# Performance work log

Hardware: AMD Instinct MI355X
Metric: run time of the kernel (lower is better)

The kernel has to match this reference:

```python
import math
import jax
import jax.numpy as jnp
from jax import lax
import numpy as np


D_MODEL = 1024
BATCH = 2
SEQ = 16384
DEPTH = 2

GRID_W = 64
CTX_LEN = 256
BRANCH_W = D_MODEL // 2
N_BRANCH = 3
EPS = 1e-6
GLA_HEADS = 4
GLA_DV = BRANCH_W // GLA_HEADS
GLA_DK = GLA_DV // 2
GLA_KW = GLA_HEADS * GLA_DK
GLA_VW = GLA_HEADS * GLA_DV
GLA_RANK = 16
GLA_GATE_NORM = 16.0
GLA_CHUNK = 64
ATTN_HD = 64
ATTN_HEADS = BRANCH_W // ATTN_HD
ATTN_KV_HEADS = ATTN_HEADS // 4
ATTN_GROUP = ATTN_HEADS // ATTN_KV_HEADS
ATTN_QW = ATTN_HEADS * ATTN_HD
ATTN_KVW = ATTN_KV_HEADS * ATTN_HD
Q_BLOCK = 128
ROPE_THETA = 10000.0
HY_W = BRANCH_W
HY_ORDER = 2
HY_EMB = 33
HY_BANDS = (HY_EMB - 1) // 2
HY_FFN = 64
HY_SHORT = 3
HY_MOD_SHIFT = 0.05
HY_DECAY_SHORT_PCT = 0.3
HY_DECAY_LONG_PCT = 1.5
HY_DECAY_TARGET = 1e-2
N_FILT = 2 * HY_ORDER * HY_W
SPLITS = (GLA_KW, GLA_KW, GLA_VW, GLA_VW, GLA_RANK, GLA_RANK,
          ATTN_QW, ATTN_KVW, ATTN_KVW, ATTN_QW,
          (HY_ORDER + 1) * HY_W, HY_W,
          N_BRANCH * D_MODEL)
N_IN = sum(SPLITS)


def rms_norm(a):
    af = a.astype(jnp.float32)
    return (af * lax.rsqrt(jnp.mean(af * af, axis=-1, keepdims=True) + EPS)).astype(a.dtype)


def heads(a, n):
    return a.reshape(a.shape[:-1] + (n, a.shape[-1] // n))


def rev(a):
    return a[:, ::-1]


def split_proj(p):
    idx = [int(i) for i in np.cumsum(SPLITS)[:-1]]
    return jnp.split(p, idx, axis=-1)


def axial_rope_angles(L):
    t = jnp.arange(L)
    row = (t // GRID_W).astype(jnp.float32)
    col = (t % GRID_W).astype(jnp.float32)
    half = ATTN_HD // 2
    inv = ROPE_THETA ** (-jnp.arange(0, half, 2, dtype=jnp.float32) / half)
    return jnp.concatenate([row[:, None] * inv, col[:, None] * inv], axis=-1)


def apply_rope(a, ang):
    af = a.astype(jnp.float32).reshape(a.shape[:-1] + (ATTN_HD // 2, 2))
    cos = jnp.cos(ang)[None, :, None, :]
    sin = jnp.sin(ang)[None, :, None, :]
    a0, a1 = af[..., 0], af[..., 1]
    out = jnp.stack([a0 * cos - a1 * sin, a0 * sin + a1 * cos], axis=-1)
    return out.reshape(a.shape).astype(a.dtype)


def gla_decays(af, ab, wa_f, ba_f, wa_b, ba_b):
    gf = jax.nn.log_sigmoid((af @ wa_f + ba_f).astype(jnp.float32)) / GLA_GATE_NORM
    gb = jax.nn.log_sigmoid((ab @ wa_b + ba_b).astype(jnp.float32)) / GLA_GATE_NORM
    return heads(gf, GLA_HEADS), heads(gb, GLA_HEADS)


def gla_scan(q, k, v, g, s0):
    b_, L, H, _ = q.shape
    dv = v.shape[-1]
    nc = L // GLA_CHUNK

    def chunks(a):
        return a.reshape(b_, nc, GLA_CHUNK, H, a.shape[-1]).transpose(1, 0, 3, 2, 4)

    mask = jnp.tril(jnp.ones((GLA_CHUNK, GLA_CHUNK), dtype=bool))[:, :, None]

    def step(s, inp):
        qc, kc, vc, gc = inp
        bcum = jnp.cumsum(gc, axis=2)
        blast = bcum[:, :, -1:, :]
        diff = bcum[:, :, :, None, :] - bcum[:, :, None, :, :]
        decay = jnp.exp(jnp.where(mask, diff, -jnp.inf))
        att = jnp.einsum('bhid,bhjd,bhijd->bhij', qc, kc, decay)
        o = (jnp.einsum('bhij,bhjv->bhiv', att, vc)
             + jnp.einsum('bhid,bhdv->bhiv', qc * jnp.exp(bcum), s))
        s_new = (jnp.exp(blast[:, :, 0, :])[..., None] * s
                 + jnp.einsum('bhjd,bhjv->bhdv', kc * jnp.exp(blast - bcum), vc))
        return s_new, o

    s_fin, o = lax.scan(step, s0, (chunks(q), chunks(k), chunks(v), chunks(g)))
    o = o.transpose(1, 0, 3, 2, 4).reshape(b_, L, H, dv)
    return o, s_fin


def gla_final_state(k, v, g):
    bcum = jnp.cumsum(g, axis=1)
    w = jnp.exp(bcum[:, -1:] - bcum)
    return jnp.einsum('blhd,blhv->bhdv', k * w, v)


def gla_out(o, norm_w, z):
    o = rms_norm(o) * norm_w.astype(jnp.float32)
    return o.reshape(o.shape[:2] + (GLA_VW,)).astype(z.dtype) * jax.nn.silu(z)


def attend(qg, keys, vals):
    s = jnp.einsum('bqgrd,bkgd->bgrqk', qg, keys).astype(jnp.float32) * (ATTN_HD ** -0.5)
    p = jax.nn.softmax(s, axis=-1).astype(vals.dtype)
    return jnp.einsum('bgrqk,bkgd->bqgrd', p, vals)


def attn_latent(q, k, v, k_ctx, v_ctx):
    b_, L = q.shape[0], q.shape[1]
    nb = L // Q_BLOCK
    keys = jnp.concatenate([k, k_ctx], axis=1)
    vals = jnp.concatenate([v, v_ctx], axis=1)
    qb = q.reshape(b_, nb, Q_BLOCK, ATTN_KV_HEADS, ATTN_GROUP, ATTN_HD).transpose(1, 0, 2, 3, 4, 5)
    o = lax.map(lambda qblk: attend(qblk, keys, vals), qb)
    return o.transpose(1, 0, 2, 3, 4, 5).reshape(b_, L, ATTN_QW)


def qk_norm(a, gain):
    return rms_norm(a) * gain


def short_conv(u, w, bias):
    L = u.shape[1]
    pad = HY_SHORT // 2
    up = jnp.pad(u, ((0, 0), (pad, pad), (0, 0)))
    out = bias
    for i in range(HY_SHORT):
        out = out + up[:, i:i + L] * w[i]
    return out


def hyena_filters(L, f1_w, f1_b, f1_freq, f2_w, f2_b, f2_freq, f3_w):
    f32 = jnp.float32
    t = jnp.linspace(0.0, 1.0, L, dtype=f32)[:, None]
    w = 2.0 * math.pi * jnp.arange(L, dtype=f32)[:, None] / L
    fr = jnp.linspace(1e-4, HY_BANDS - 1, HY_BANDS, dtype=f32)[None]
    emb = jnp.concatenate([t, jnp.cos(fr * w), -jnp.sin(fr * w)], axis=-1)
    h = jnp.sin(f1_freq.astype(f32) * (emb @ f1_w.astype(f32) + f1_b.astype(f32)))
    h = jnp.sin(f2_freq.astype(f32) * (h @ f2_w.astype(f32) + f2_b.astype(f32)))
    h = h @ f3_w.astype(f32)
    deltas = jnp.abs(jnp.linspace(math.log(HY_DECAY_TARGET) / HY_DECAY_SHORT_PCT,
                                  math.log(HY_DECAY_TARGET) / HY_DECAY_LONG_PCT, N_FILT, dtype=f32))
    h = h * (jnp.exp(-t * deltas) + HY_MOD_SHIFT)
    h = h / jnp.sum(jnp.abs(h), axis=0, keepdims=True)
    return h.reshape(L, HY_ORDER, 2, HY_W)


def bidir_long_conv(z, hf, hb):
    L = z.shape[1]
    filt = jnp.concatenate([hf, jnp.zeros_like(hf[:1]), hb[:0:-1]], axis=0)
    ff = jnp.fft.rfft(filt, axis=0)
    zf = jnp.fft.rfft(z, n=2 * L, axis=1)
    return jnp.fft.irfft(zf * ff[None], n=2 * L, axis=1)[:, :L]


def hyena_mix(u, conv_w, conv_b, f1_w, f1_b, f1_freq, f2_w, f2_b, f2_freq, f3_w, skip):
    L = u.shape[1]
    u = short_conv(u, conv_w, conv_b)
    v, x1, x2 = jnp.split(u, HY_ORDER + 1, axis=-1)
    h = hyena_filters(L, f1_w, f1_b, f1_freq, f2_w, f2_b, f2_freq, f3_w)
    z = v.astype(jnp.float32)
    for o, gt in enumerate((x1, x2)):
        z = gt.astype(jnp.float32) * (bidir_long_conv(z, h[:, o, 0], h[:, o, 1])
                                      + skip[o].astype(jnp.float32) * z)
    return z.astype(u.dtype)


def merge_branches(y_gla, y_attn, y_hy, mg, w_g, w_a, w_h, w_o):
    m = jax.nn.sigmoid(mg.astype(jnp.float32)).astype(y_gla.dtype)
    m_g, m_a, m_h = jnp.split(m, N_BRANCH, axis=-1)
    y = m_g * (y_gla @ w_g) + m_a * (y_attn @ w_a) + m_h * (y_hy @ w_h)
    return y @ w_o


def setup_inputs(seed: int = 0) -> dict:
    key = jax.random.key(seed)
    ks = jax.random.split(key, 32)
    f32 = jnp.float32
    D = D_MODEL

    def nrm(k, shape, scale):
        return scale * jax.random.normal(k, shape, f32)

    return {
        'x': nrm(ks[0], (BATCH, SEQ, D), 1.0),
        'c': nrm(ks[1], (BATCH, D), 1.0),
        'ctx': nrm(ks[2], (BATCH, CTX_LEN, D), 1.0),
        'c_ctx': nrm(ks[3], (D,), 1.0),
        'w_ada': nrm(ks[4], (DEPTH, D, 3 * D), 0.5 * D ** -0.5),
        'b_ada': nrm(ks[5], (DEPTH, 3 * D), 0.02),
        'w_in': nrm(ks[6], (DEPTH, D, N_IN), D ** -0.5),
        'gla_wa_f': nrm(ks[7], (DEPTH, GLA_RANK, GLA_KW), GLA_RANK ** -0.5),
        'gla_ba_f': nrm(ks[8], (DEPTH, GLA_KW), 0.1),
        'gla_wa_b': nrm(ks[9], (DEPTH, GLA_RANK, GLA_KW), GLA_RANK ** -0.5),
        'gla_ba_b': nrm(ks[10], (DEPTH, GLA_KW), 0.1),
        'gla_norm': 1.0 + nrm(ks[11], (DEPTH, GLA_DV), 0.02),
        'attn_qnorm': 1.0 + nrm(ks[12], (DEPTH, ATTN_HD), 0.02),
        'attn_knorm': 1.0 + nrm(ks[13], (DEPTH, ATTN_HD), 0.02),
        'hy_conv_w': nrm(ks[14], (DEPTH, HY_SHORT, (HY_ORDER + 1) * HY_W), HY_SHORT ** -0.5),
        'hy_conv_b': nrm(ks[15], (DEPTH, (HY_ORDER + 1) * HY_W), 0.02),
        'hy_f1_w': nrm(ks[16], (DEPTH, HY_EMB, HY_FFN), HY_EMB ** -0.5),
        'hy_f1_b': nrm(ks[17], (DEPTH, HY_FFN), 0.1),
        'hy_f1_freq': 1.0 + nrm(ks[18], (DEPTH, HY_FFN), 0.02),
        'hy_f2_w': nrm(ks[19], (DEPTH, HY_FFN, HY_FFN), HY_FFN ** -0.5),
        'hy_f2_b': nrm(ks[20], (DEPTH, HY_FFN), 0.1),
        'hy_f2_freq': 1.0 + nrm(ks[21], (DEPTH, HY_FFN), 0.02),
        'hy_f3_w': nrm(ks[22], (DEPTH, HY_FFN, N_FILT), HY_FFN ** -0.5),
        'hy_skip': nrm(ks[23], (DEPTH, HY_ORDER, HY_W), 0.5),
        'w_br_gla': nrm(ks[24], (DEPTH, BRANCH_W, D), BRANCH_W ** -0.5),
        'w_br_attn': nrm(ks[25], (DEPTH, BRANCH_W, D), BRANCH_W ** -0.5),
        'w_br_hy': nrm(ks[26], (DEPTH, BRANCH_W, D), BRANCH_W ** -0.5),
        'w_out': nrm(ks[27], (DEPTH, D, D), D ** -0.5),
        'final_norm': 1.0 + nrm(ks[28], (D,), 0.02),
    }


def reference(x, c, ctx, c_ctx, w_ada, b_ada, w_in, gla_wa_f, gla_ba_f, gla_wa_b, gla_ba_b,
              gla_norm, attn_qnorm, attn_knorm, hy_conv_w, hy_conv_b, hy_f1_w, hy_f1_b,
              hy_f1_freq, hy_f2_w, hy_f2_b, hy_f2_freq, hy_f3_w, hy_skip, w_br_gla, w_br_attn,
              w_br_hy, w_out, final_norm):
    b_ = x.shape[0]
    L = x.shape[1]
    Lc = ctx.shape[1]
    ang = axial_rope_angles(L)
    s_lat = jax.nn.silu(c)
    s_ctx = jax.nn.silu(c_ctx)
    zero_state = jnp.zeros((b_, GLA_HEADS, GLA_DK, GLA_DV), jnp.float32)
    gla_scale = GLA_DK ** -0.5

    for l in range(DEPTH):
        need_ctx = l < DEPTH - 1
        shift, scale, gate = jnp.split(s_lat @ w_ada[l] + b_ada[l], 3, axis=-1)
        shift_c, scale_c, gate_c = jnp.split(s_ctx @ w_ada[l] + b_ada[l], 3, axis=-1)
# ... rest of the reference not shown
```

## Files before the change

kernel.hip:

```cpp
#include <hip/hip_runtime.h>
#include <hip/hip_cooperative_groups.h>
#include <cstdio>
namespace cg = cooperative_groups;

typedef unsigned short u16;
typedef __attribute__((ext_vector_type(8))) short bf16x8;
typedef __attribute__((ext_vector_type(16))) float f32x16;
typedef __attribute__((ext_vector_type(4))) unsigned u32x4;
typedef __attribute__((ext_vector_type(2))) unsigned u32x2;
#define DI __device__ __forceinline__
#define MFMA(a, b, c) __builtin_amdgcn_mfma_f32_32x32x16_bf16((a), (b), (c), 0, 0, 0)

#ifndef MULTI_LAUNCH
#define MULTI_LAUNCH 0
#endif

constexpr int D = 1024, NBATCH = 2, L = 16384, LC = 256, TB = L + LC, R = NBATCH * TB;
constexpr int NIN = 7968;
constexpr int NP = 2208;
constexpr int NCH = 2688;
constexpr int PC_GQ = 0, PC_GK = 256, PC_GZ = 512, PC_AF = 1024, PC_AQ = 1056, PC_AK = 1568, PC_AZ = 1696;
constexpr int CH_YU = 0, CH_YZ = 1536, CH_GV = 2048, CH_AV = 2560;
constexpr int NCK = 260;
constexpr float EPS = 1e-6f;
// ... 28 lines not shown
      *conv_w, *conv_b, *f1_w, *f1_b, *f1_freq, *f2_w, *f2_b, *f2_freq, *f3_w, *skip, *w_g, *w_a, *w_h, *w_o, *final_norm;
  float* out;
  char* ws;
  long long phase_lo, phase_hi;
};

typedef __attribute__((ext_vector_type(2))) float f32x2v;
typedef __attribute__((ext_vector_type(2))) __bf16 bf16x2v;
DI u16 f2bf(float x) { return __builtin_bit_cast(u16, (__bf16)x); }
DI float bf2f(u16 v) { return __uint_as_float(((unsigned)v) << 16); }
DI unsigned pack2(float a, float b) { f32x2v v = {a, b}; return __builtin_bit_cast(unsigned, __builtin_convertvector(v, bf16x2v)); }
DI float bflo(unsigned u) { return __uint_as_float(u << 16); }
DI float bfhi(unsigned u) { return __uint_as_float(u & 0xffff0000u); }
DI float silu_f(float x) { return x / (1.f + __expf(-x)); }
DI float wave_sum(float v) {
#pragma unroll
  for (int o = 32; o >= 1; o >>= 1) v += __shfl_xor(v, o);
  return v;
}
DI int crow(int reg, int h) { return (reg & 3) + 8 * (reg >> 2) + 4 * h; }
DI f32x16 zero16() { f32x16 z; for (int i = 0; i < 16; ++i) z[i] = 0.f; return z; }
DI bf16x8 pack8(const f32x16& x, int s) {
  u32x4 u;
  u.x = pack2(x[8 * s + 0], x[8 * s + 1]); u.y = pack2(x[8 * s + 2], x[8 * s + 3]);
  u.z = pack2(x[8 * s + 4], x[8 * s + 5]); u.w = pack2(x[8 * s + 6], x[8 * s + 7]);
  return __builtin_bit_cast(bf16x8, u);
}
DI bf16x8 ld2x64(const u16* p0, const u16* p1) {
  u32x2 a = *(const u32x2*)p0, b = *(const u32x2*)p1;
  u32x4 u; u.x = a.x; u.y = a.y; u.z = b.x; u.w = b.y;
  return __builtin_bit_cast(bf16x8, u);
}
DI float2 cmul(float2 a, float2 b) { return make_float2(a.x * b.x - a.y * b.y, a.x * b.y + a.y * b.x); }
DI float2 cadd(float2 a, float2 b) { return make_float2(a.x + b.x, a.y + b.y); }
DI float2 csub(float2 a, float2 b) { return make_float2(a.x - b.x, a.y - b.y); }

DI const float* xrow_in(const Params& p, int layer, int row) {
  int b = row / TB, tk = row - b * TB;
  if (tk < LC) return (layer == 0 ? p.ctx : (const float*)(p.ws + OFF_CTX1)) + (size_t)(b * LC + tk) * D;
  return (layer == 0 ? p.x : (const float*)p.out) + (size_t)(b * L + tk - LC) * D;
}
DI float* xrow_out(const Params& p, int row) {
  int b = row / TB, tk = row - b * TB;
  if (tk < LC) return (float*)(p.ws + OFF_CTX1) + (size_t)(b * LC + tk) * D;
  return p.out + (size_t)(b * L + tk - LC) * D;
}
DI const float* pk(const Params& p, int off) { return (const float*)(p.ws + OFF_PK) + off; }
DI int modvec_of(int row) { int b = row / TB, tk = row - b * TB; return tk < LC ? 2 : b; }

struct ALoadN {
  const u16* A; int lda;
  template <int BM> DI void fetch(u32x4 (&r)[BM / 64], int k0, int tid) const {
#pragma unroll
    for (int i = 0; i < BM / 64; ++i) { int q = tid + NT * i; r[i] = *(const u32x4*)(A + (size_t)(q >> 3) * lda + k0 + (q & 7) * 8); }
  }
  template <int BM> DI void commit(const u32x4 (&r)[BM / 64], u16* As, int tid) const {
#pragma unroll
    for (int i = 0; i < BM / 64; ++i) { int q = tid + NT * i; *(u32x4*)(As + (q >> 3) * LDT + (q & 7) * 8) = r[i]; }
  }
};
struct ALoadT {
  const u16* A; size_t chs;
  template <int BM> DI void fetch(u32x4 (&r)[BM / 64], int k0, int tid) const {
#pragma unroll
    for (int i = 0; i < 2; ++i) { int q = tid + NT * i; r[i] = *(const u32x4*)(A + (size_t)(k0 + (q >> 4)) * chs + (q & 15) * 8); }
  }
  template <int BM> DI void commit(const u32x4 (&r)[BM / 64], u16* As, int tid) const {
#pragma unroll
    for (int i = 0; i < 2; ++i) {
      int q = tid + NT * i; int ch = q >> 4, t0 = (q & 15) * 8;
      unsigned w[4] = {r[i].x, r[i].y, r[i].z, r[i].w};
#pragma unroll
      for (int e = 0; e < 4; ++e) { As[(t0 + 2 * e) * LDT + ch] = (u16)(w[e] & 0xffffu); As[(t0 + 2 * e + 1) * LDT + ch] = (u16)(w[e] >> 16); }
    }
  }
};

template <int BM, int KSU>
DI void gemm_compute(const u16* Ac, const u16* Bc, int wm, int wn, int r, int h, f32x16 (&acc)[BM / 128][2]) {
#pragma unroll KSU
  for (int ks = 0; ks < 4; ++ks) {
    bf16x8 a[BM / 128], b[2];
#pragma unroll
    for (int i = 0; i < BM / 128; ++i) a[i] = *(const bf16x8*)(Ac + (wm * (BM / 4) + i * 32 + r) * LDT + ks * 16 + h * 8);
#pragma unroll
    for (int j = 0; j < 2; ++j) b[j] = *(const bf16x8*)(Bc + (wn * 64 + j * 32 + r) * LDT + ks * 16 + h * 8);
#pragma unroll
    for (int i = 0; i < BM / 128; ++i)
#pragma unroll
      for (int j = 0; j < 2; ++j) acc[i][j] = MFMA(a[i], b[j], acc[i][j]);
  }
}
DI void fetch_b(u32x4 (&rb)[2], const u16* Bt, int ldb, int k0, int tid) {
#pragma unroll
  for (int i = 0; i < 2; ++i) { int q = tid + NT * i; rb[i] = *(const u32x4*)(Bt + (size_t)(q >> 3) * ldb + k0 + (q & 7) * 8); }
}
DI void commit_b(const u32x4 (&rb)[2], u16* Bs, int tid) {
#pragma unroll
  for (int i = 0; i < 2; ++i) { int q = tid + NT * i; *(u32x4*)(Bs + (q >> 3) * LDT + (q & 7) * 8) = rb[i]; }
}
template <int BM, class AL, int KSU = 4, int K = 1024>
DI void gemm_tile(const AL& al, const u16* __restrict__ Bt, int ldb, char* smem, f32x16 (&acc)[BM / 128][2]) {
  u16* As0 = (u16*)smem;
  u16* As1 = As0 + BM * LDT;
  u16* Bs0 = As0 + 2 * BM * LDT;
  u16* Bs1 = Bs0 + 128 * LDT;
  const int tid = threadIdx.x, lane = tid & 63, wid = tid >> 6, r = lane & 31, h = lane >> 5;
  const int wm = wid & 3, wn = wid >> 2;
  u32x4 ra0[BM / 64], rb0[2], ra1[BM / 64], rb1[2];
  constexpr int KT = K >> 6;
  al.template fetch<BM>(ra0, 0, tid); fetch_b(rb0, Bt, ldb, 0, tid); asm volatile("" ::: "memory");
  al.template fetch<BM>(ra1, 64, tid); fetch_b(rb1, Bt, ldb, 64, tid); asm volatile("" ::: "memory");
  __syncthreads();
  al.template commit<BM>(ra0, As0, tid); commit_b(rb0, Bs0, tid);
  __syncthreads();
  if (KT > 2) { al.template fetch<BM>(ra0, 128, tid); fetch_b(rb0, Bt, ldb, 128, tid); asm volatile("" ::: "memory"); }
#pragma unroll
  for (int kt = 0; kt < KT; kt += 2) {
    al.template commit<BM>(ra1, As1, tid); commit_b(rb1, Bs1, tid);
    asm volatile("" ::: "memory");
    if (kt + 3 < KT) { al.template fetch<BM>(ra1, (kt + 3) * 64, tid); fetch_b(rb1, Bt, ldb, (kt + 3) * 64, tid); asm volatile("" ::: "memory"); }
    gemm_compute<BM, KSU>(As0, Bs0, wm, wn, r, h, acc);
    __syncthreads();
    if (kt + 2 < KT) {
      al.template commit<BM>(ra0, As0, tid); commit_b(rb0, Bs0, tid);
      asm volatile("" ::: "memory");
    }
    if (kt + 4 < KT) { al.template fetch<BM>(ra0, (kt + 4) * 64, tid); fetch_b(rb0, Bt, ldb, (kt + 4) * 64, tid); asm volatile("" ::: "memory"); }
    gemm_compute<BM, KSU>(As1, Bs1, wm, wn, r, h, acc);
    __syncthreads();
  }
}

DI void phase0(const Params& p, char* smem) {
  const int tid = threadIdx.x, lane = tid & 63, wid = tid >> 6, bid = blockIdx.x, nb = gridDim.x;
  float* sm = (float*)smem;
  {
    float* PKW = (float*)(p.ws + OFF_PK);
    const int gt = bid * NT + tid, gn = nb * NT;
#define PKCP(src, off, cnt) for (int i = gt; i < (cnt); i += gn) PKW[(off) + i] = (src)[i];
    PKCP(p.wa_f, PK_WAF, 8192) PKCP(p.ba_f, PK_BAF, 512) PKCP(p.wa_b, PK_WAB, 8192) PKCP(p.ba_b, PK_BAB, 512)
    PKCP(p.gla_norm, PK_GN, 256) PKCP(p.qnorm, PK_QN, 128) PKCP(p.knorm, PK_KN, 128) PKCP(p.conv_w, PK_CW, 9216)
    PKCP(p.conv_b, PK_CB, 3072) PKCP(p.skip, PK_SK, 2048) PKCP(p.final_norm, PK_FN, 1024) PKCP(p.f3_w, PK_F3, 262144)
#undef PKCP
  }
  float* mod = (float*)(p.ws + OFF_MOD);
  for (int task = bid; task < 96; task += nb) {
    const int l = task / 48, cb = task % 48, col = cb * 64 + lane;
    const float* W = p.w_ada + (size_t)l * 1024 * 3072;
    float a0 = 0.f, a1 = 0.f, a2 = 0.f;
#pragma unroll 8
    for (int k = wid * 128; k < wid * 128 + 128; ++k) {
      float wv = W[(size_t)k * 3072 + col];
      a0 += silu_f(p.c[k]) * wv; a1 += silu_f(p.c[1024 + k]) * wv; a2 += silu_f(p.c_ctx[k]) * wv;
    }
    __syncthreads();
    sm[(wid * 3 + 0) * 64 + lane] = a0; sm[(wid * 3 + 1) * 64 + lane] = a1; sm[(wid * 3 + 2) * 64 + lane] = a2;
    __syncthreads();
    if (tid < 192) {
      int v = tid >> 6; float s = p.b_ada[l * 3072 + col];
      for (int w = 0; w < 8; ++w) s += sm[(w * 3 + v) * 64 + lane];
      mod[(l * 3 + v) * 3072 + col] = s;
    }
    __syncthreads();
  }
  for (int it = bid; it < (2 * TB) / 8; it += nb) {
    const int gr = it * 8 + wid, l = gr / TB, rr = gr - l * TB;
    const bool lat = rr < L; const int t = lat ? rr : rr - L; const int Lq = lat ? L : LC;
    float* em = sm + wid * 104; float* h1 = em + 40;
    __syncthreads();
    if (lane < 33) {
      float v;
      if (lane == 0) v = (float)t / (float)(Lq - 1);
      else {
        int bi = (lane - 1) & 15; float fr = 1e-4f + (float)bi * ((15.f - 1e-4f) / 15.f);
        float w = 6.283185307179586f * (float)t / (float)Lq;
        v = (lane <= 16) ? cosf(fr * w) : -sinf(fr * w);
      }
      em[lane] = v;
    }
    __syncthreads();
    {
      float a = p.f1_b[l * 64 + lane];
      for (int e = 0; e < 33; ++e) a += em[e] * p.f1_w[(l * 33 + e) * 64 + lane];
// ... 13 lines not shown
    constexpr int T_IN = 16 * 249, T_BR = 8 * 32, T_OUT = 16 * 32, T_LAYER = T_IN + 3 * T_BR + T_OUT;
    float* tile = sm;
    for (int task = bid; task < 2 * T_LAYER; task += nb) {
      const int l = task / T_LAYER; int tt = task - l * T_LAYER;
      const float* src; u16* dst; int K, N, kt, ntile;
      char* wt = p.ws + OFF_WT + (size_t)l * WT_LAYER;
      if (tt < T_IN) { src = p.w_in + (size_t)l * 1024 * NIN; dst = (u16*)wt; K = 1024; N = NIN; kt = tt / 249; ntile = tt % 249; }
      else if (tt < T_IN + 3 * T_BR) {
        tt -= T_IN; int br = tt / T_BR; tt -= br * T_BR;
        src = (br == 0 ? p.w_g : (br == 1 ? p.w_a : p.w_h)) + (size_t)l * 512 * 1024; dst = (u16*)(wt + WT_IN + br * WT_BR);
        K = 512; N = 1024; kt = tt / 32; ntile = tt % 32;
      } else { tt -= T_IN + 3 * T_BR; src = p.w_o + (size_t)l * 1024 * 1024; dst = (u16*)(wt + WT_IN + 3 * WT_BR); K = 1024; N = 1024; kt = tt / 32; ntile = tt % 32; }
      const int k0 = kt * 64, n0 = ntile * 32;
#pragma unroll
      for (int i = 0; i < 4; ++i) { int kk = (tid >> 5) + 16 * i, nn = tid & 31; tile[kk * 33 + nn] = src[(size_t)(k0 + kk) * N + n0 + nn]; }
      __syncthreads();
#pragma unroll
      for (int i = 0; i < 4; ++i) { int nn = (tid >> 6) + 8 * i, kk = tid & 63; dst[(size_t)(n0 + nn) * K + k0 + kk] = f2bf(tile[kk * 33 + nn]); }
      __syncthreads();
    }
  }
}

DI void phase_norm(const Params& p, int l) {
  const int tid = threadIdx.x, lane = tid & 63, wid = tid >> 6;
  const float* mod = (const float*)(p.ws + OFF_MOD);
  u16* H = (u16*)(p.ws + OFF_H);
  for (int row = blockIdx.x * 8 + wid; row < R; row += gridDim.x * 8) {
    const float* src = xrow_in(p, l, row);
    const float* mv = mod + (l * 3 + modvec_of(row)) * 3072;
    float4 xv[4]; float ss = 0.f;
#pragma unroll
    for (int i = 0; i < 4; ++i) { xv[i] = *(const float4*)(src + (i * 64 + lane) * 4); ss += xv[i].x * xv[i].x + xv[i].y * xv[i].y + xv[i].z * xv[i].z + xv[i].w * xv[i].w; }
    ss = wave_sum(ss);
    const float rs = rsqrtf(ss * (1.f / 1024.f) + EPS);
#pragma unroll
    for (int i = 0; i < 4; ++i) {
      const int col = (i * 64 + lane) * 4;
      float4 sh = *(const float4*)(mv + col), sc = *(const float4*)(mv + 1024 + col);
      u32x2 o;
      o.x = pack2(xv[i].x * rs * (1.f + sc.x) + sh.x, xv[i].y * rs * (1.f + sc.y) + sh.y);
      o.y = pack2(xv[i].z * rs * (1.f + sc.z) + sh.z, xv[i].w * rs * (1.f + sc.w) + sh.w);
      *(u32x2*)(H + (size_t)row * 1024 + col) = o;
    }
  }
}

DI void phase_proj(const Params& p, int l, char* smem) {
  const int tid = threadIdx.x, lane = tid & 63, wid = tid >> 6, r = lane & 31, h = lane >> 5, wm = wid & 3, wn = wid >> 2;
  const u16* H = (const u16*)(p.ws + OFF_H);
  const u16* WT = (const u16*)(p.ws + OFF_WT + (size_t)l * WT_LAYER);
  u16* P = (u16*)(p.ws + OFF_P);
  u16* CT = (u16*)(p.ws + OFF_CT);
  const int xcd = blockIdx.x & 7, nloc = gridDim.x >> 3;
  for (int q = blockIdx.x >> 3; q < 5 * 156; q += nloc) {
    const int g = q / 156, rem = q - g * 156, nt = rem >> 2, mt = (g * 4 + (rem & 3)) * 8 + xcd;
    if (mt >= 130) continue;
    const int m0 = mt * 256, n0 = nt * 128;
    f32x16 acc[2][2];
#pragma unroll
    for (int i = 0; i < 2; ++i) for (int j = 0; j < 2; ++j) acc[i][j] = zero16();
    ALoadN al{H + (size_t)m0 * 1024, 1024};
    gemm_tile<256, ALoadN, 4, 1024>(al, WT + (size_t)n0 * 1024, 1024, smem, acc);
    const int b = m0 / TB, tk0 = m0 - b * TB;
#pragma unroll
    for (int j = 0; j < 2; ++j) {
      const int cb = n0 + wn * 64 + j * 32;
      if (cb >= 4896) continue;
      bool chan; int cm;
      if (cb < 512) { chan = false; cm = cb; }
      else if (cb < 1024) { chan = true; cm = CH_GV + cb - 512; }
      else if (cb < 2208) { chan = false; cm = cb - 512; }
      else if (cb < 2336) { chan = true; cm = CH_AV + cb - 2208; }
      else if (cb < 2848) { chan = false; cm = cb - 640; }
      else { chan = true; cm = cb - 2848; }
#pragma unroll
      for (int i = 0; i < 2; ++i) {
        const int rbase = wm * 64 + i * 32;
        if (!chan) {
#pragma unroll
          for (int reg = 0; reg < 16; ++reg) P[(size_t)(m0 + rbase + crow(reg, h)) * NP + cm + r] = f2bf(acc[i][j][reg]);
        } else {
#pragma unroll
          for (int g = 0; g < 4; ++g) {
            u32x2 o; o.x = pack2(acc[i][j][4 * g], acc[i][j][4 * g + 1]); o.y = pack2(acc[i][j][4 * g + 2], acc[i][j][4 * g + 3]);
            *(u32x2*)(CT + ((size_t)(cm + r) * 2 + b) * TB + tk0 + rbase + 8 * g + 4 * h) = o;
          }
        }
      }
    }
  }
}

DI void attn_prep(const Params& p, int l, int dry) {
  const int tid = threadIdx.x, lane = tid & 63, wid = tid >> 6;
  u16* P = (u16*)(p.ws + OFF_P);
  const float gq = pk(p, PK_QN)[l * 64 + lane], gk = pk(p, PK_KN)[l * 64 + lane];
  for (int row = blockIdx.x * 8 + wid; row < R; row += gridDim.x * 8) {
    u16* Pr = P + (size_t)row * NP;
    const int b = row / TB, tk = row - b * TB;
    float cs = 1.f, sn = 0.f;
    if (tk >= LC) {
      const int t = tk - LC, pi = lane >> 1;
      const float pos = (pi < 16) ? (float)(t >> 6) : (float)(t & 63);
      const float inv = powf(10000.f, -(float)(2 * (pi & 15)) / 32.f);
      sincosf(pos * inv, &sn, &cs);
    }
#pragma unroll
    for (int hd = 0; hd < 10; ++hd) {
      const int col = (hd < 8) ? PC_AQ + hd * 64 + lane : PC_AK + (hd - 8) * 64 + lane;
      float v = bf2f(Pr[col]);
      const float ss = wave_sum(v * v);
      v = v * rsqrtf(ss * (1.f / 64.f) + EPS) * (hd < 8 ? gq : gk);
      const float pv = __shfl_xor(v, 1);
      float o = (lane & 1) ? (pv * sn + v * cs) : (v * cs - pv * sn);
      if (hd < 8) o *= 0.125f * 1.4426950408889634f;
      if (!dry) Pr[col] = f2bf(o);
    }
  }
}

DI void fft_fwd(float2* X, int tid) {
#pragma unroll 1
  for (int h2 = 4096; h2 >= 1; h2 >>= 2) {
    const float inv4 = 0.25f / (float)h2;
#pragma unroll 2
    for (int i = 0; i < 8; ++i) {
      const int g = tid + NT * i, jp = g & (h2 - 1), base = ((g - jp) << 2) + jp;
      float2 e0 = X[base], e1 = X[base + h2], e2 = X[base + 2 * h2], e3 = X[base + 3 * h2];
      const float fr = (float)jp * inv4;
      const float2 T1 = make_float2(__builtin_amdgcn_cosf(fr), -__builtin_amdgcn_sinf(fr));
      const float2 T2 = cmul(T1, T1);
      float2 a0 = cadd(e0, e2), a2 = cmul(csub(e0, e2), T1);
      float2 a1 = cadd(e1, e3), d13 = cmul(csub(e1, e3), T1);
      float2 a3 = make_float2(d13.y, -d13.x);
      X[base] = cadd(a0, a1); X[base + h2] = cmul(csub(a0, a1), T2);
      X[base + 2 * h2] = cadd(a2, a3); X[base + 3 * h2] = cmul(csub(a2, a3), T2);
    }
    __syncthreads();
  }
// ... 8 lines not shown
      float2 e0 = X[base], e1 = X[base + h1], e2 = X[base + 2 * h1], e3 = X[base + 3 * h1];
      const float fr = (float)jp * inv4;
      const float2 V = make_float2(__builtin_amdgcn_cosf(fr), __builtin_amdgcn_sinf(fr));
      const float2 Wc = cmul(V, V);
      float2 t1 = cmul(e1, Wc), t3 = cmul(e3, Wc);
      float2 a0 = cadd(e0, t1), a1 = csub(e0, t1), a2 = cadd(e2, t3), a3 = csub(e2, t3);
      float2 u2 = cmul(a2, V), u3 = cmul(a3, V);
      u3 = make_float2(-u3.y, u3.x);
      X[base] = cadd(a0, u2); X[base + 2 * h1] = csub(a0, u2);
      X[base + h1] = cadd(a1, u3); X[base + 3 * h1] = csub(a1, u3);
    }
    __syncthreads();
  }
}
DI float sconv_at(const u16* src, int t, int len, float w0, float w1, float w2, float bb) {
  float ym = t > 0 ? bf2f(src[t - 1]) : 0.f, y0 = bf2f(src[t]), yp = t < len - 1 ? bf2f(src[t + 1]) : 0.f;
  return bb + w0 * ym + w1 * y0 + w2 * yp;
}
DI float hy_delta(int col) {
  const float A0 = -4.605170185988091f / 0.3f, A1 = -4.605170185988091f / 1.5f;
  return fabsf(A0 + (A1 - A0) * ((float)col / 2047.f));
}

DI void hyena_latent_task(const Params& p, int l, int c, char* smem, int dry) {
  float2* X = (float2*)smem;
  float* red = (float*)(smem + 131072);
  const int tid = threadIdx.x, lane = tid & 63, wid = tid >> 6;
  u16* CT = (u16*)(p.ws + OFF_CT);
  float2* FE = (float2*)(p.ws + OFF_FS + (size_t)blockIdx.x * 262144);
  float2* FO = FE + 16384;
  const float* h2T = (const float*)(p.ws + OFF_H2T) + (size_t)l * 64 * L;
  const float* f3w = pk(p, PK_F3) + (size_t)l * 64 * 2048;
  const float* cw = pk(p, PK_CW) + (size_t)l * 3 * 1536;
  const float* cbv = pk(p, PK_CB) + (size_t)l * 1536;
  const float vw0 = cw[c], vw1 = cw[1536 + c], vw2 = cw[3072 + c], vbb = cbv[c];
  const u16* v0 = CT + ((size_t)(CH_YU + c) * 2 + 0) * TB + LC;
  const u16* v1 = CT + ((size_t)(CH_YU + c) * 2 + 1) * TB + LC;
  u16* z10 = CT + ((size_t)(CH_YU + 512 + c) * 2 + 0) * TB + LC;
  u16* z11 = CT + ((size_t)(CH_YU + 512 + c) * 2 + 1) * TB + LC;
#pragma unroll 1
  for (int o = 0; o < 2; ++o) {
    const int cf = o * 1024 + c, cbk = cf + 512;
    float sf = 0.f, sb = 0.f;
    __syncthreads();
#ifdef PROBE_FFT
    fft_fwd(X, tid); fft_inv(X, tid);
#endif
#pragma unroll 1
    for (int half = 0; half < 2; ++half) {
      float af[16], ab[16];
#pragma unroll
      for (int i = 0; i < 16; ++i) { af[i] = 0.f; ab[i] = 0.f; }
#pragma unroll 1
      for (int j = 0; j < 64; ++j) {
        const float wf = f3w[j * 2048 + cf], wb = f3w[j * 2048 + cbk];
        const float* hrow = h2T + (size_t)j * L + tid + half * 16 * NT;
#pragma unroll
        for (int i = 0; i < 16; ++i) { const float hv = hrow[NT * i]; af[i] += hv * wf; ab[i] += hv * wb; }
      }
      const float df = hy_delta(cf), db = hy_delta(cbk);
#pragma unroll
      for (int i = 0; i < 16; ++i) {
        const int t = tid + NT * (i + half * 16); const float tt = (float)t / (float)(L - 1);
        const float vf = af[i] * (__expf(-tt * df) + 0.05f), vb = ab[i] * (__expf(-tt * db) + 0.05f);
        sf += fabsf(vf); sb += fabsf(vb);
        X[t].x = vf;
        if (t >= 1) X[L - t].y = vb; else X[0].y = 0.f;
      }
    }
    sf = wave_sum(sf); sb = wave_sum(sb);
    if (lane == 0) { red[wid] = sf; red[8 + wid] = sb; }
    __syncthreads();
    float nf = 0.f, nbk = 0.f;
#pragma unroll
    for (int w = 0; w < 8; ++w) { nf += red[w]; nbk += red[8 + w]; }
    const float inv_f = 1.f / nf, inv_b = 1.f / nbk;
#pragma unroll 8
    for (int i = 0; i < 32; ++i) { const int n = tid + NT * i; const float2 s = X[n]; FO[n] = s; X[n] = make_float2(s.x * inv_f + s.y * inv_b, 0.f); }
    __syncthreads();
    fft_fwd(X, tid);
#pragma unroll 8
    for (int i = 0; i < 32; ++i) { const int n = tid + NT * i; FE[n] = X[n]; }
    __syncthreads();
#pragma unroll 8
    for (int i = 0; i < 32; ++i) {
      const int n = tid + NT * i; const float2 s = FO[n]; const float dd = s.x * inv_f - s.y * inv_b; const float fr = (float)n * (1.f / 32768.f);
      X[n] = make_float2(dd * __builtin_amdgcn_cosf(fr), -dd * __builtin_amdgcn_sinf(fr));
    }
    __syncthreads();
    fft_fwd(X, tid);
#pragma unroll 8
    for (int i = 0; i < 32; ++i) { const int n = tid + NT * i; FO[n] = X[n]; }
    __syncthreads();
#pragma unroll 8
    for (int i = 0; i < 32; ++i) {
      const int n = tid + NT * i;
      float2 zz;
      if (o == 0) { zz.x = sconv_at(v0, n, L, vw0, vw1, vw2, vbb); zz.y = sconv_at(v1, n, L, vw0, vw1, vw2, vbb); }
      else { zz.x = bf2f(z10[n]); zz.y = bf2f(z11[n]); }
      X[n] = zz;
    }
    __syncthreads();
    fft_fwd(X, tid);
#pragma unroll 8
    for (int i = 0; i < 32; ++i) { const int n = tid + NT * i; X[n] = cmul(X[n], FE[n]); }
    __syncthreads();
    fft_inv(X, tid);
#pragma unroll 8
    for (int i = 0; i < 32; ++i) { const int n = tid + NT * i; FE[n] = X[n]; }
    __syncthreads();
#pragma unroll 8
// ... 398 lines not shown
#pragma unroll
      for (int kk = 0; kk < 2; ++kk)
#pragma unroll
        for (int s = 0; s < 2; ++s) {
          const bf16x8 pb = pack8(st[kk], s);
#pragma unroll
          for (int mt = 0; mt < 2; ++mt) {
            const u16* vp = Vc + (mt * 32 + r) * LDT + kk * 32 + 16 * s + 4 * h;
            O[mt] = MFMA(ld2x64(vp, vp + 8), pb, O[mt]);
          }
        }
      if (kt + 1 < ntiles) { *(u32x4*)(Ks + (cur ^ 1) * 64 * LDT + lr * LDT + lc) = rk; *(u32x4*)(Vs + (cur ^ 1) * 64 * LDT + lr * LDT + lc) = rv; }
      __syncthreads();
    }
  }
  lsum += __shfl_xor(lsum, 32);
  const float inv = 1.f / lsum;
  u16* op = P + qrow * NP + PC_AQ + hq * 64 + 4 * h;
  const u16* zp = P + qrow * NP + PC_AZ + hq * 64 + 4 * h;
#pragma unroll
  for (int mt = 0; mt < 2; ++mt)
#pragma unroll
    for (int gg = 0; gg < 4; ++gg) {
      const u32x2 zz = *(const u32x2*)(zp + mt * 32 + 8 * gg);
      u32x2 out;
      out.x = pack2(O[mt][4 * gg] * inv * silu_f(bflo(zz.x)), O[mt][4 * gg + 1] * inv * silu_f(bfhi(zz.x)));
      out.y = pack2(O[mt][4 * gg + 2] * inv * silu_f(bflo(zz.y)), O[mt][4 * gg + 3] * inv * silu_f(bfhi(zz.y)));
      if (!dry) *(u32x2*)(op + mt * 32 + 8 * gg) = out;
    }
}

DI void merge_accum(f32x16 (&ysum)[2], const f32x16 (&am)[1][2], const f32x16 (&ab)[1][2]) {
#pragma unroll
  for (int j = 0; j < 2; ++j)
#pragma unroll
    for (int i = 0; i < 16; ++i) ysum[j][i] += ab[0][j][i] / (1.f + __expf(-am[0][j][i]));
}
DI void phase_merge(const Params& p, int l, char* smem) {
  const int tid = threadIdx.x, lane = tid & 63, wid = tid >> 6, r = lane & 31, h = lane >> 5, wm = wid & 3, wn = wid >> 2;
  const int xcd = blockIdx.x & 7, nloc = gridDim.x >> 3;
  for (int q = blockIdx.x >> 3; q < 33 * 8; q += nloc) {
    const int mt = (q >> 3) * 8 + xcd, nt = q & 7, m0 = mt * 128, n0 = nt * 128;
    if (mt >= 260) continue;
    const int b = m0 / TB, tk0 = m0 - b * TB;
    if (l == 1 && tk0 < LC) continue;
    const u16* H = (const u16*)(p.ws + OFF_H) + (size_t)m0 * 1024;
    const u16* WM = (const u16*)(p.ws + OFF_WT + (size_t)l * WT_LAYER) + (size_t)(4896 + n0) * 1024;
    const u16* WBR = (const u16*)(p.ws + OFF_WT + (size_t)l * WT_LAYER + WT_IN) + (size_t)n0 * 512;
    f32x16 ysum[2] = {zero16(), zero16()};
#pragma unroll 1
    for (int br = 0; br < 2; ++br) {
      f32x16 am[1][2] = {{zero16(), zero16()}};
      ALoadN ah{H, 1024};
      gemm_tile<128, ALoadN, 1, 1024>(ah, WM + (size_t)br * 1024 * 1024, 1024, smem, am);
      f32x16 ab[1][2] = {{zero16(), zero16()}};
      ALoadN ay{(const u16*)(p.ws + OFF_P) + (size_t)m0 * NP + (br == 0 ? PC_GZ : PC_AQ), NP};
      gemm_tile<128, ALoadN, 1, 512>(ay, WBR + (size_t)br * 1024 * 512, 512, smem, ab);
      merge_accum(ysum, am, ab);
    }
    {
      f32x16 am[1][2] = {{zero16(), zero16()}};
      ALoadN ah{H, 1024};
      gemm_tile<128, ALoadN, 1, 1024>(ah, WM + (size_t)2 * 1024 * 1024, 1024, smem, am);
      f32x16 ab[1][2] = {{zero16(), zero16()}};
      ALoadT ay{(const u16*)(p.ws + OFF_CT) + ((size_t)CH_YZ * 2 + b) * TB + tk0, (size_t)2 * TB};
      gemm_tile<128, ALoadT, 1, 512>(ay, WBR + (size_t)2 * 1024 * 512, 512, smem, ab);
      merge_accum(ysum, am, ab);
    }
    u16* Y = (u16*)(p.ws + OFF_Y) + (size_t)(m0 + wm * 32 + 4 * h) * 1024 + n0 + wn * 64 + r;
#pragma unroll
    for (int j = 0; j < 2; ++j)
#pragma unroll
      for (int reg = 0; reg < 16; ++reg) Y[(size_t)((reg & 3) + 8 * (reg >> 2)) * 1024 + j * 32] = f2bf(ysum[j][reg]);
  }
}

DI void phase_out(const Params& p, int l, char* smem) {
  const int tid = threadIdx.x, lane = tid & 63, wid = tid >> 6, r = lane & 31, h = lane >> 5, wm = wid & 3, wn = wid >> 2;
  const u16* Y = (const u16*)(p.ws + OFF_Y);
  const u16* WO = (const u16*)(p.ws + OFF_WT + (size_t)l * WT_LAYER + WT_IN + 3 * WT_BR);
  const float* mod = (const float*)(p.ws + OFF_MOD);
  const int xcd = blockIdx.x & 7, nloc = gridDim.x >> 3;
  for (int q = blockIdx.x >> 3; q < 33 * 8; q += nloc) {
    const int mt = (q >> 3) * 8 + xcd, nt = q & 7, m0 = mt * 128, n0 = nt * 128;
    if (mt >= 260) continue;
    const int b = m0 / TB, tk0 = m0 - b * TB;
    if (l == 1 && tk0 < LC) continue;
    f32x16 acc[1][2] = {{zero16(), zero16()}};
    ALoadN ay{Y + (size_t)m0 * 1024, 1024};
    gemm_tile<128, ALoadN, 4, 1024>(ay, WO + (size_t)n0 * 1024, 1024, smem, acc);
    const float* gv = mod + (l * 3 + (tk0 < LC ? 2 : b)) * 3072 + 2048;
    const float* xin = xrow_in(p, l, m0);
    float* xout = xrow_out(p, m0);
#pragma unroll
    for (int j = 0; j < 2; ++j) {
      const int col = n0 + wn * 64 + j * 32 + r;
      const float gate = gv[col];
#pragma unroll
      for (int reg = 0; reg < 16; ++reg) {
        const size_t off = (size_t)(wm * 32 + crow(reg, h)) * D + col;
        xout[off] = xin[off] + gate * acc[0][j][reg];
      }
    }
  }
}

DI void phase_final(const Params& p) {
  const int tid = threadIdx.x, lane = tid & 63, wid = tid >> 6;
  for (int row = blockIdx.x * 8 + wid; row < NBATCH * L; row += gridDim.x * 8) {
    float* src = p.out + (size_t)row * D;
    float4 xv[4]; float ss = 0.f;
#pragma unroll
    for (int i = 0; i < 4; ++i) { xv[i] = *(const float4*)(src + (i * 64 + lane) * 4); ss += xv[i].x * xv[i].x + xv[i].y * xv[i].y + xv[i].z * xv[i].z + xv[i].w * xv[i].w; }
    ss = wave_sum(ss);
    const float rs = rsqrtf(ss * (1.f / 1024.f) + EPS);
#pragma unroll
    for (int i = 0; i < 4; ++i) {
      const int col = (i * 64 + lane) * 4;
      const float4 fw = *(const float4*)(pk(p, PK_FN) + col);
      *(float4*)(src + col) = make_float4(xv[i].x * rs * fw.x, xv[i].y * rs * fw.y, xv[i].z * rs * fw.z, xv[i].w * rs * fw.w);
    }
  }
}

DI void run_phase(const Params& p, int ph, char* smem, int dry = 0) {
  const int bid = blockIdx.x, nb = gridDim.x;
  if (ph == 0) { phase0(p, smem); return; }
  if (ph == 17) { phase_final(p); return; }
  const int l = (ph - 1) >> 3, s = (ph - 1) & 7;
  switch (s) {
    case 0: phase_norm(p, l); break;
    case 1: phase_proj(p, l, smem); break;
    case 2: {
      attn_prep(p, l, dry);
      if (l == 0) for (int c = bid; c < 512; c += nb) hyena_ctx_task(p, l, c, smem, dry);
      for (int c = bid; c < 512; c += nb) hyena_latent_task(p, l, c, smem, dry);
    } break;
    case 3: for (int t = bid; t < 16 * NCK; t += nb) gla_g1_task(p, l, t / NCK, t % NCK, smem); break;
    case 4: gla_g2(p, dry); break;
    case 5: {
      for (int it = bid; it < 1024; it += nb) { const int b = it >> 9, g = (it >> 8) & 1, qb = it & 255; attn_item(p, l, b, g, LC + qb * 64, NCK, smem, dry); }
      if (l == 0) for (int it = bid; it < 16; it += nb) { const int b = it >> 3, g = (it >> 2) & 1, qb = it & 3; attn_item(p, l, b, g, qb * 64, 4, smem, dry); }
      const int c0 = (l == 0) ? 0 : 4, per = NCK - c0;
      for (int t = bid; t < 8 * per; t += nb) { const int bh = t / per, ci = c0 + t % per; gla_g3_task(p, l, bh >> 2, bh & 3, ci, smem, dry); }
    } break;
    case 6: phase_merge(p, l, smem); break;
    case 7: phase_out(p, l, smem); break;
  }
}

#if MULTI_LAUNCH
template <int PH> __global__ void __launch_bounds__(NT) phase_kernel(Params p) {
  extern __shared__ __attribute__((aligned(16))) char smem[];
  run_phase(p, PH, smem);
}
template <int PH> static void launch_phase(const Params& p, int grid, hipStream_t stream) {
// ... 66 lines not shown
```

Baseline: 8.750 ms.

## Prefetch next output tile across GEMM tiles, stage proj epilogue via LDS, tweak loads

Splits the GEMM tile routine into prime and run stages so the output-projection phase can prefetch the next tile's first K-slices while the current tile finishes, hiding pipeline startup latency. The input-projection epilogue now stages accumulators through shared memory so results go out as 16-byte vectorized writes instead of scattered 2-byte stores. Global load addressing switches to 32-bit offsets, the Hyena FFN loop processes two rows per iteration, and the merge GEMM unroll factor is raised. The changes add LDS traffic, an extra barrier and register pressure, and the 32-bit offsets could overflow on larger shapes.

New measurement: 8.597 ms. About the same (-1.8%).

```diff
diff --git a/kernel.hip b/kernel.hip
--- a/kernel.hip
+++ b/kernel.hip
@@ -104,7 +104,7 @@
   const u16* A; int lda;
   template <int BM> DI void fetch(u32x4 (&r)[BM / 64], int k0, int tid) const {
 #pragma unroll
-    for (int i = 0; i < BM / 64; ++i) { int q = tid + NT * i; r[i] = *(const u32x4*)(A + (size_t)(q >> 3) * lda + k0 + (q & 7) * 8); }
+    for (int i = 0; i < BM / 64; ++i) { const int q = tid + NT * i; const unsigned off = (unsigned)((q >> 3) * lda + (q & 7) * 8); r[i] = *(const u32x4*)(A + off + k0); }
   }
   template <int BM> DI void commit(const u32x4 (&r)[BM / 64], u16* As, int tid) const {
 #pragma unroll
@@ -115,7 +115,7 @@
   const u16* A; size_t chs;
   template <int BM> DI void fetch(u32x4 (&r)[BM / 64], int k0, int tid) const {
 #pragma unroll
-    for (int i = 0; i < 2; ++i) { int q = tid + NT * i; r[i] = *(const u32x4*)(A + (size_t)(k0 + (q >> 4)) * chs + (q & 15) * 8); }
+    for (int i = 0; i < 2; ++i) { const int q = tid + NT * i; const unsigned off = (unsigned)((q >> 4) * (int)chs + (q & 15) * 8); r[i] = *(const u32x4*)(A + off + (unsigned)(k0 * (int)chs)); }
   }
   template <int BM> DI void commit(const u32x4 (&r)[BM / 64], u16* As, int tid) const {
 #pragma unroll
@@ -145,43 +145,58 @@
 }
 DI void fetch_b(u32x4 (&rb)[2], const u16* Bt, int ldb, int k0, int tid) {
 #pragma unroll
-  for (int i = 0; i < 2; ++i) { int q = tid + NT * i; rb[i] = *(const u32x4*)(Bt + (size_t)(q >> 3) * ldb + k0 + (q & 7) * 8); }
+  for (int i = 0; i < 2; ++i) { const int q = tid + NT * i; const unsigned off = (unsigned)((q >> 3) * ldb + (q & 7) * 8); rb[i] = *(const u32x4*)(Bt + off + k0); }
 }
 DI void commit_b(const u32x4 (&rb)[2], u16* Bs, int tid) {
 #pragma unroll
   for (int i = 0; i < 2; ++i) { int q = tid + NT * i; *(u32x4*)(Bs + (q >> 3) * LDT + (q & 7) * 8) = rb[i]; }
 }
-template <int BM, class AL, int KSU = 4, int K = 1024>
-DI void gemm_tile(const AL& al, const u16* __restrict__ Bt, int ldb, char* smem, f32x16 (&acc)[BM / 128][2]) {
+template <int BM> struct GemmRegs { u32x4 ra0[BM / 64], rb0[2], ra1[BM / 64], rb1[2]; };
+#define GFENCE asm volatile("" ::: "memory")
+template <int BM, class AL>
+DI void gemm_prime(GemmRegs<BM>& g, const AL& al, const u16* __restrict__ Bt, int ldb, char* smem) {
+  u16* As0 = (u16*)smem;
+  u16* Bs0 = As0 + 2 * BM * LDT;
+  const int tid = threadIdx.x;
+  al.template fetch<BM>(g.ra0, 0, tid); fetch_b(g.rb0, Bt, ldb, 0, tid); GFENCE;
+  al.template fetch<BM>(g.ra1, 64, tid); fetch_b(g.rb1, Bt, ldb, 64, tid); GFENCE;
+  __syncthreads();
+  al.template commit<BM>(g.ra0, As0, tid); commit_b(g.rb0, Bs0, tid);
+  __syncthreads();
+  al.template fetch<BM>(g.ra0, 128, tid); fetch_b(g.rb0, Bt, ldb, 128, tid); GFENCE;
+}
+template <int BM, class AL, int KSU, int K, class ALN>
+DI void gemm_run(GemmRegs<BM>& g, const AL& al, const u16* __restrict__ Bt, int ldb, const ALN& aln, const u16* __restrict__ Btn, int ldbn,
+                 bool hasnext, char* smem, f32x16 (&acc)[BM / 128][2]) {
   u16* As0 = (u16*)smem;
   u16* As1 = As0 + BM * LDT;
   u16* Bs0 = As0 + 2 * BM * LDT;
   u16* Bs1 = Bs0 + 128 * LDT;
   const int tid = threadIdx.x, lane = tid & 63, wid = tid >> 6, r = lane & 31, h = lane >> 5;
   const int wm = wid & 3, wn = wid >> 2;
-  u32x4 ra0[BM / 64], rb0[2], ra1[BM / 64], rb1[2];
   constexpr int KT = K >> 6;
-  al.template fetch<BM>(ra0, 0, tid); fetch_b(rb0, Bt, ldb, 0, tid); asm volatile("" ::: "memory");
-  al.template fetch<BM>(ra1, 64, tid); fetch_b(rb1, Bt, ldb, 64, tid); asm volatile("" ::: "memory");
-  __syncthreads();
-  al.template commit<BM>(ra0, As0, tid); commit_b(rb0, Bs0, tid);
-  __syncthreads();
-  if (KT > 2) { al.template fetch<BM>(ra0, 128, tid); fetch_b(rb0, Bt, ldb, 128, tid); asm volatile("" ::: "memory"); }
 #pragma unroll
   for (int kt = 0; kt < KT; kt += 2) {
-    al.template commit<BM>(ra1, As1, tid); commit_b(rb1, Bs1, tid);
-    asm volatile("" ::: "memory");
-    if (kt + 3 < KT) { al.template fetch<BM>(ra1, (kt + 3) * 64, tid); fetch_b(rb1, Bt, ldb, (kt + 3) * 64, tid); asm volatile("" ::: "memory"); }
+    al.template commit<BM>(g.ra1, As1, tid); commit_b(g.rb1, Bs1, tid);
+    GFENCE;
+    if (kt + 3 < KT) { al.template fetch<BM>(g.ra1, (kt + 3) * 64, tid); fetch_b(g.rb1, Bt, ldb, (kt + 3) * 64, tid); GFENCE; }
+    else if (hasnext) { aln.template fetch<BM>(g.ra1, (kt + 3 - KT) * 64, tid); fetch_b(g.rb1, Btn, ldbn, (kt + 3 - KT) * 64, tid); GFENCE; }
     gemm_compute<BM, KSU>(As0, Bs0, wm, wn, r, h, acc);
     __syncthreads();
-    if (kt + 2 < KT) {
-      al.template commit<BM>(ra0, As0, tid); commit_b(rb0, Bs0, tid);
-      asm volatile("" ::: "memory");
-    }
-    if (kt + 4 < KT) { al.template fetch<BM>(ra0, (kt + 4) * 64, tid); fetch_b(rb0, Bt, ldb, (kt + 4) * 64, tid); asm volatile("" ::: "memory"); }
+    if (kt + 2 < KT) { al.template commit<BM>(g.ra0, As0, tid); commit_b(g.rb0, Bs0, tid); GFENCE; }
+    else if (hasnext) { aln.template commit<BM>(g.ra0, As0, tid); commit_b(g.rb0, Bs0, tid); GFENCE; }
+    if (kt + 4 < KT) { al.template fetch<BM>(g.ra0, (kt + 4) * 64, tid); fetch_b(g.rb0, Bt, ldb, (kt + 4) * 64, tid); GFENCE; }
+    else if (hasnext) { aln.template fetch<BM>(g.ra0, (kt + 4 - KT) * 64, tid); fetch_b(g.rb0, Btn, ldbn, (kt + 4 - KT) * 64, tid); GFENCE; }
     gemm_compute<BM, KSU>(As1, Bs1, wm, wn, r, h, acc);
     __syncthreads();
   }
+}
+
+template <int BM, class AL, int KSU = 4, int K = 1024>
+DI void gemm_tile(const AL& al, const u16* __restrict__ Bt, int ldb, char* smem, f32x16 (&acc)[BM / 128][2]) {
+  GemmRegs<BM> g;
+  gemm_prime<BM>(g, al, Bt, ldb, smem);
+  gemm_run<BM, AL, KSU, K, AL>(g, al, Bt, ldb, al, Bt, ldb, false, smem, acc);
 }
 
 DI void phase0(const Params& p, char* smem) {
@@ -301,6 +316,8 @@
   const u16* WT = (const u16*)(p.ws + OFF_WT + (size_t)l * WT_LAYER);
   u16* P = (u16*)(p.ws + OFF_P);
   u16* CT = (u16*)(p.ws + OFF_CT);
+  u16* Tt = (u16*)smem;
+  constexpr int LDE = 260;
   const int xcd = blockIdx.x & 7, nloc = gridDim.x >> 3;
   for (int q = blockIdx.x >> 3; q < 5 * 156; q += nloc) {
     const int g = q / 156, rem = q - g * 156, nt = rem >> 2, mt = (g * 4 + (rem & 3)) * 8 + xcd;
@@ -313,8 +330,18 @@
     gemm_tile<256, ALoadN, 4, 1024>(al, WT + (size_t)n0 * 1024, 1024, smem, acc);
     const int b = m0 / TB, tk0 = m0 - b * TB;
 #pragma unroll
-    for (int j = 0; j < 2; ++j) {
-      const int cb = n0 + wn * 64 + j * 32;
+    for (int i = 0; i < 2; ++i)
+#pragma unroll
+      for (int j = 0; j < 2; ++j)
+#pragma unroll
+        for (int g4 = 0; g4 < 4; ++g4) {
+          u32x2 o; o.x = pack2(acc[i][j][4 * g4], acc[i][j][4 * g4 + 1]); o.y = pack2(acc[i][j][4 * g4 + 2], acc[i][j][4 * g4 + 3]);
+          *(u32x2*)(Tt + (wn * 64 + j * 32 + r) * LDE + wm * 64 + i * 32 + 8 * g4 + 4 * h) = o;
+        }
+    __syncthreads();
+#pragma unroll 1
+    for (int cg = 0; cg < 4; ++cg) {
+      const int cb = n0 + cg * 32;
       if (cb >= 4896) continue;
       bool chan; int cm;
       if (cb < 512) { chan = false; cm = cb; }
@@ -323,18 +350,23 @@
       else if (cb < 2336) { chan = true; cm = CH_AV + cb - 2208; }
       else if (cb < 2848) { chan = false; cm = cb - 640; }
       else { chan = true; cm = cb - 2848; }
-#pragma unroll
-      for (int i = 0; i < 2; ++i) {
-        const int rbase = wm * 64 + i * 32;
-        if (!chan) {
-#pragma unroll
-          for (int reg = 0; reg < 16; ++reg) P[(size_t)(m0 + rbase + crow(reg, h)) * NP + cm + r] = f2bf(acc[i][j][reg]);
-        } else {
-#pragma unroll
-          for (int g = 0; g < 4; ++g) {
-            u32x2 o; o.x = pack2(acc[i][j][4 * g], acc[i][j][4 * g + 1]); o.y = pack2(acc[i][j][4 * g + 2], acc[i][j][4 * g + 3]);
-            *(u32x2*)(CT + ((size_t)(cm + r) * 2 + b) * TB + tk0 + rbase + 8 * g + 4 * h) = o;
-          }
+      if (chan) {
+#pragma unroll
+        for (int k = 0; k < 2; ++k) {
+          const int idx = tid + NT * k, ch = idx >> 5, t8 = idx & 31;
+          const u16* sp = Tt + (cg * 32 + ch) * LDE + t8 * 8;
+          const u32x2 lo = *(const u32x2*)sp, hi = *(const u32x2*)(sp + 4);
+          *(u32x4*)(CT + ((size_t)(cm + ch) * 2 + b) * TB + tk0 + t8 * 8) = u32x4{lo.x, lo.y, hi.x, hi.y};
+        }
+      } else {
+#pragma unroll
+        for (int k = 0; k < 2; ++k) {
+          const int idx = tid + NT * k, row = idx >> 2, c8 = idx & 3;
+          const u16* sp = Tt + (cg * 32 + c8 * 8) * LDE + row;
+          u32x4 o;
+          o.x = (unsigned)sp[0] | ((unsigned)sp[LDE] << 16); o.y = (unsigned)sp[2 * LDE] | ((unsigned)sp[3 * LDE] << 16);
+          o.z = (unsigned)sp[4 * LDE] | ((unsigned)sp[5 * LDE] << 16); o.w = (unsigned)sp[6 * LDE] | ((unsigned)sp[7 * LDE] << 16);
+          *(u32x4*)(P + (size_t)(m0 + row) * NP + cm + c8 * 8) = o;
         }
       }
     }
@@ -449,11 +481,14 @@
 #pragma unroll
       for (int i = 0; i < 16; ++i) { af[i] = 0.f; ab[i] = 0.f; }
 #pragma unroll 1
-      for (int j = 0; j < 64; ++j) {
-        const float wf = f3w[j * 2048 + cf], wb = f3w[j * 2048 + cbk];
+      for (int j = 0; j < 64; j += 2) {
+        const float wf0 = f3w[j * 2048 + cf], wb0 = f3w[j * 2048 + cbk], wf1 = f3w[(j + 1) * 2048 + cf], wb1 = f3w[(j + 1) * 2048 + cbk];
         const float* hrow = h2T + (size_t)j * L + tid + half * 16 * NT;
-#pragma unroll
-        for (int i = 0; i < 16; ++i) { const float hv = hrow[NT * i]; af[i] += hv * wf; ab[i] += hv * wb; }
+        float hv0[16], hv1[16];
+#pragma unroll
+        for (int i = 0; i < 16; ++i) { hv0[i] = hrow[NT * i]; hv1[i] = hrow[L + NT * i]; }
+#pragma unroll
+        for (int i = 0; i < 16; ++i) { af[i] += hv0[i] * wf0 + hv1[i] * wf1; ab[i] += hv0[i] * wb0 + hv1[i] * wb1; }
       }
       const float df = hy_delta(cf), db = hy_delta(cbk);
 #pragma unroll
@@ -958,19 +993,19 @@
     for (int br = 0; br < 2; ++br) {
       f32x16 am[1][2] = {{zero16(), zero16()}};
       ALoadN ah{H, 1024};
-      gemm_tile<128, ALoadN, 1, 1024>(ah, WM + (size_t)br * 1024 * 1024, 1024, smem, am);
+      gemm_tile<128, ALoadN, 2, 1024>(ah, WM + (size_t)br * 1024 * 1024, 1024, smem, am);
       f32x16 ab[1][2] = {{zero16(), zero16()}};
       ALoadN ay{(const u16*)(p.ws + OFF_P) + (size_t)m0 * NP + (br == 0 ? PC_GZ : PC_AQ), NP};
-      gemm_tile<128, ALoadN, 1, 512>(ay, WBR + (size_t)br * 1024 * 512, 512, smem, ab);
+      gemm_tile<128, ALoadN, 2, 512>(ay, WBR + (size_t)br * 1024 * 512, 512, smem, ab);
       merge_accum(ysum, am, ab);
     }
     {
       f32x16 am[1][2] = {{zero16(), zero16()}};
       ALoadN ah{H, 1024};
-      gemm_tile<128, ALoadN, 1, 1024>(ah, WM + (size_t)2 * 1024 * 1024, 1024, smem, am);
+      gemm_tile<128, ALoadN, 2, 1024>(ah, WM + (size_t)2 * 1024 * 1024, 1024, smem, am);
       f32x16 ab[1][2] = {{zero16(), zero16()}};
       ALoadT ay{(const u16*)(p.ws + OFF_CT) + ((size_t)CH_YZ * 2 + b) * TB + tk0, (size_t)2 * TB};
-      gemm_tile<128, ALoadT, 1, 512>(ay, WBR + (size_t)2 * 1024 * 512, 512, smem, ab);
+      gemm_tile<128, ALoadT, 2, 512>(ay, WBR + (size_t)2 * 1024 * 512, 512, smem, ab);
       merge_accum(ysum, am, ab);
     }
     u16* Y = (u16*)(p.ws + OFF_Y) + (size_t)(m0 + wm * 32 + 4 * h) * 1024 + n0 + wn * 64 + r;
@@ -983,18 +1018,29 @@
 
 DI void phase_out(const Params& p, int l, char* smem) {
   const int tid = threadIdx.x, lane = tid & 63, wid = tid >> 6, r = lane & 31, h = lane >> 5, wm = wid & 3, wn = wid >> 2;
-  const u16* Y = (const u16*)(p.ws + OFF_Y);
+  const u16* Yb = (const u16*)(p.ws + OFF_Y);
   const u16* WO = (const u16*)(p.ws + OFF_WT + (size_t)l * WT_LAYER + WT_IN + 3 * WT_BR);
   const float* mod = (const float*)(p.ws + OFF_MOD);
   const int xcd = blockIdx.x & 7, nloc = gridDim.x >> 3;
-  for (int q = blockIdx.x >> 3; q < 33 * 8; q += nloc) {
-    const int mt = (q >> 3) * 8 + xcd, nt = q & 7, m0 = mt * 128, n0 = nt * 128;
-    if (mt >= 260) continue;
+  auto tile_of = [&](int q, int& m0, int& n0) -> bool {
+    const int mt = (q >> 3) * 8 + xcd; m0 = mt * 128; n0 = (q & 7) * 128;
+    if (mt >= 260) return false;
     const int b = m0 / TB, tk0 = m0 - b * TB;
-    if (l == 1 && tk0 < LC) continue;
+    return !(l == 1 && tk0 < LC);
+  };
+  auto next_q = [&](int q) -> int { int m, n; for (q += nloc; q < 33 * 8; q += nloc) if (tile_of(q, m, n)) return q; return -1; };
+  int q = (int)(blockIdx.x >> 3) - nloc; q = next_q(q);
+  if (q < 0) return;
+  int m0, n0; tile_of(q, m0, n0);
+  GemmRegs<128> gr;
+  { ALoadN ay{Yb + (size_t)m0 * 1024, 1024}; gemm_prime<128>(gr, ay, WO + (size_t)n0 * 1024, 1024, smem); }
+  while (true) {
+    const int qn = next_q(q);
+    int m0n = 0, n0n = 0; if (qn >= 0) tile_of(qn, m0n, n0n);
+    const int b = m0 / TB, tk0 = m0 - b * TB;
     f32x16 acc[1][2] = {{zero16(), zero16()}};
-    ALoadN ay{Y + (size_t)m0 * 1024, 1024};
-    gemm_tile<128, ALoadN, 4, 1024>(ay, WO + (size_t)n0 * 1024, 1024, smem, acc);
+    const ALoadN ay{Yb + (size_t)m0 * 1024, 1024}, ayn{Yb + (size_t)m0n * 1024, 1024};
+    gemm_run<128, ALoadN, 4, 1024, ALoadN>(gr, ay, WO + (size_t)n0 * 1024, 1024, ayn, WO + (size_t)n0n * 1024, 1024, qn >= 0, smem, acc);
     const float* gv = mod + (l * 3 + (tk0 < LC ? 2 : b)) * 3072 + 2048;
     const float* xin = xrow_in(p, l, m0);
     float* xout = xrow_out(p, m0);
@@ -1008,6 +1054,8 @@
         xout[off] = xin[off] + gate * acc[0][j][reg];
       }
     }
+    if (qn < 0) break;
+    q = qn; m0 = m0n; n0 = n0n;
   }
 }
 
```
